# Optimization experiments

Hardware: AMD Instinct MI355X
Metric: run time of the kernel (lower is better)

The kernel has to match this reference:

```python
import jax, jax.numpy as jnp
from jax import lax

D_MODEL = 1024
BATCH = 2
SEQ = 16384
DEPTH = 2
DEC_BATCH = 32
DEC_SEQ = 64
PAST_LEN = 1024

CHUNK = 64
N_MEM = 256
EPS = 1e-6
MLA_HEADS = 8
Q_RANK = 256
KV_RANK = 128
NOPE_DIM = 64
ROPE_DIM = 32
QK_DIM = NOPE_DIM + ROPE_DIM
V_DIM = 64
ROPE_THETA = 10000.0
MLA_SCALE = QK_DIM ** -0.5
Q_BLOCK = 128
ML_HEADS = 4
ML_DH = 128
ML_WIDTH = ML_HEADS * ML_DH
CONV_W = 4
XA_HEADS = 4
XA_DH = D_MODEL // XA_HEADS
XA_SCALE = XA_DH ** -0.5
D_FF = 4 * D_MODEL
OFF_QA = 0
OFF_KVA = OFF_QA + Q_RANK
OFF_KR = OFF_KVA + KV_RANK
OFF_MQK = OFF_KR + ROPE_DIM
OFF_MV = OFF_MQK + 2 * ML_WIDTH
OFF_MI = OFF_MV + ML_WIDTH
OFF_MF = OFF_MI + ML_HEADS
OFF_MO = OFF_MF + ML_HEADS
IN_COLS = OFF_MO + ML_WIDTH


f32 = jnp.float32


def rmsnorm(x, g):
    x32 = x.astype(f32)
    y = x32 * lax.rsqrt(jnp.mean(x32 * x32, axis=-1, keepdims=True) + EPS)
    return (y * g.astype(f32)).astype(x.dtype)


def apply_rope(x, pos):
    half = ROPE_DIM // 2
    inv_freq = ROPE_THETA ** (-jnp.arange(half, dtype=f32) / half)
    ang = pos.astype(f32)[:, None] * inv_freq[None, :]
    ang = ang.reshape(ang.shape[:1] + (1,) * (x.ndim - 3) + (half,))
    cos, sin = jnp.cos(ang), jnp.sin(ang)
    x32 = x.astype(f32)
    x1, x2 = x32[..., :half], x32[..., half:]
    return jnp.concatenate([x1 * cos - x2 * sin, x1 * sin + x2 * cos], axis=-1).astype(x.dtype)


def causal_conv(x, buf, w, b):
    S = x.shape[1]
    xp = jnp.concatenate([buf.astype(x.dtype), x], axis=1)
    y = b + sum(xp[:, j:j + S] * w[j] for j in range(CONV_W))
    return jax.nn.silu(y), xp[:, S:]


def softmax_attend(q, k, v, mask, scale):
    s = jnp.einsum('bqhd,bkhd->bhqk', q.astype(f32), k.astype(f32)) * scale
    if mask is not None:
        s = jnp.where(mask, s, -jnp.inf)
    p = jax.nn.softmax(s, axis=-1)
    return jnp.einsum('bhqk,bkhd->bqhd', p, v.astype(f32)).astype(v.dtype)


def split_projections(p, pos, conv_buf, P):
    B, S, _ = p.shape
    q_lat = rmsnorm(p[..., OFF_QA:OFF_KVA], P['g_qa'])
    q = (q_lat @ P['w_q_up']).reshape(B, S, MLA_HEADS, QK_DIM)
    q = jnp.concatenate([q[..., :NOPE_DIM], apply_rope(q[..., NOPE_DIM:], pos)], axis=-1)
    q = rmsnorm(q, P['g_qnorm'])
    c_kv = rmsnorm(p[..., OFF_KVA:OFF_KR], P['g_kva'])
    k_rope = apply_rope(p[..., OFF_KR:OFF_MQK], pos)
    qk, new_buf = causal_conv(p[..., OFF_MQK:OFF_MV], conv_buf, P['w_conv'], P['b_conv'])
    mq = qk[..., :ML_WIDTH].reshape(B, S, ML_HEADS, ML_DH)
    mk = qk[..., ML_WIDTH:].reshape(B, S, ML_HEADS, ML_DH) * (ML_DH ** -0.5)
    mv = p[..., OFF_MV:OFF_MI].reshape(B, S, ML_HEADS, ML_DH)
    ig = (p[..., OFF_MI:OFF_MF] + P['b_igate']).astype(f32)
    logf = jax.nn.log_sigmoid((p[..., OFF_MF:OFF_MO] + P['b_fgate']).astype(f32))
    og = jax.nn.sigmoid(p[..., OFF_MO:IN_COLS])
    return q, c_kv, k_rope, mq, mk, mv, ig, logf, og, new_buf


def mla_kv(c_kv, k_rope, P):
    B, T, _ = c_kv.shape
    kv = (c_kv @ P['w_kv_up']).reshape(B, T, MLA_HEADS, NOPE_DIM + V_DIM)
    k_r = jnp.broadcast_to(k_rope[:, :, None, :], (B, T, MLA_HEADS, ROPE_DIM))
    k = rmsnorm(jnp.concatenate([kv[..., :NOPE_DIM], k_r], axis=-1), P['g_knorm'])
    return k, kv[..., NOPE_DIM:]


def mla_prompt(q, k, v):
    B, S = q.shape[:2]
    nb = S // Q_BLOCK
    qb = jnp.moveaxis(q.reshape(B, nb, Q_BLOCK, MLA_HEADS, QK_DIM), 1, 0)
    k_chunk = jnp.arange(S) // CHUNK

    def block(args):
        qi, bi = args
        q_chunk = (bi * Q_BLOCK + jnp.arange(Q_BLOCK)) // CHUNK
        mask = k_chunk[None, :] <= q_chunk[:, None]
        return softmax_attend(qi, k, v, mask, MLA_SCALE)

    o = lax.map(block, (qb, jnp.arange(nb)))
    return jnp.moveaxis(o, 0, 1).reshape(B, S, MLA_HEADS * V_DIM)


def mlstm_chunk(state, q, k, v, ig, logf):
    C, n, m = state
    q, k, v = (jnp.swapaxes(a, 1, 2) for a in (q, k, v))
    ig, logf = jnp.swapaxes(ig, 1, 2), jnp.swapaxes(logf, 1, 2)
    L = q.shape[2]
    b = jnp.cumsum(logf, axis=-1)
    causal = jnp.tril(jnp.ones((L, L), dtype=bool))
    d = jnp.where(causal, b[..., :, None] - b[..., None, :] + ig[..., None, :], -jnp.inf)
    inter = b + m[..., None]
    m_t = jnp.maximum(inter, jnp.max(d, axis=-1))
    w = jnp.exp(d - m_t[..., None])
    a_inter = jnp.exp(inter - m_t)
    sqk = jnp.einsum('bhtd,bhsd->bhts', q, k) * w
    num = a_inter[..., None] * jnp.einsum('bhtd,bhde->bhte', q, C) + jnp.einsum('bhts,bhse->bhte', sqk, v)
    qn = a_inter * jnp.einsum('bhtd,bhd->bht', q, n) + jnp.sum(sqk, axis=-1)
    h = num / jnp.maximum(jnp.abs(qn), jnp.exp(-m_t))[..., None]
    b_last = b[..., -1]
    m_end = m_t[..., -1]
    decay = jnp.exp(b_last + m - m_end)
    wk = jnp.exp(b_last[..., None] - b + ig - m_end[..., None])
    C_new = decay[..., None, None] * C + jnp.einsum('bhs,bhsd,bhse->bhde', wk, k, v)
    n_new = decay[..., None] * n + jnp.einsum('bhs,bhsd->bhd', wk, k)
    return jnp.swapaxes(h, 1, 2), (C_new, n_new, m_end)


def mlstm_prompt(mq, mk, mv, ig, logf):
    B, S = mq.shape[:2]
    nc = S // CHUNK

    def to_chunks(a):
        return jnp.moveaxis(a.astype(f32).reshape((B, nc, CHUNK) + a.shape[2:]), 1, 0)

    init = (jnp.zeros((B, ML_HEADS, ML_DH, ML_DH), f32),
            jnp.zeros((B, ML_HEADS, ML_DH), f32),
            jnp.zeros((B, ML_HEADS), f32))

    def step(carry, xs):
        h, carry = mlstm_chunk(carry, *xs)
        return carry, h

    st, h = lax.scan(step, init, tuple(to_chunks(a) for a in (mq, mk, mv, ig, logf)))
    return jnp.moveaxis(h, 0, 1).reshape(B, S, ML_HEADS, ML_DH), st


def mem_kv(mem, P):
    B = mem.shape[0]
    hm = rmsnorm(mem, P['g_mem'])
    k = rmsnorm((hm @ P['w_xk']).reshape(B, N_MEM, XA_HEADS, XA_DH), P['g_xk'])
    v = (hm @ P['w_xv']).reshape(B, N_MEM, XA_HEADS, XA_DH)
    return k, v


def run_layer(x, pos, conv_buf, mlstm_state, past_ckv, past_krope, mem_k, mem_v, P, prompt):
    B, S, _ = x.shape
    p = rmsnorm(x, P['g_mix']) @ P['w_in']
    q, c_kv, k_rope, mq, mk, mv, ig, logf, og, new_buf = split_projections(p, pos, conv_buf, P)
    if prompt:
        k, v = mla_kv(c_kv, k_rope, P)
        a = mla_prompt(q, k, v)
        hm, st = mlstm_prompt(mq, mk, mv, ig, logf)
    else:
        k, v = mla_kv(jnp.concatenate([past_ckv.astype(c_kv.dtype), c_kv], axis=1),
                      jnp.concatenate([past_krope.astype(k_rope.dtype), k_rope], axis=1), P)
        a = softmax_attend(q, k, v, None, MLA_SCALE).reshape(B, S, MLA_HEADS * V_DIM)
        hm, st = mlstm_chunk(tuple(s.astype(f32) for s in mlstm_state),
                             mq.astype(f32), mk.astype(f32), mv.astype(f32), ig, logf)
    hm = rmsnorm(hm.astype(x.dtype), P['g_mhead']).reshape(B, S, ML_WIDTH) * og
    x = x + jnp.concatenate([a, hm], axis=-1) @ P['w_out']
    hx = rmsnorm(x, P['g_xattn'])
    qx = rmsnorm((hx @ P['w_xq']).reshape(B, S, XA_HEADS, XA_DH), P['g_xq'])
    ox = softmax_attend(qx, mem_k, mem_v, None, XA_SCALE).reshape(B, S, D_MODEL)
    x = x + ox @ P['w_xo']
    hf = rmsnorm(x, P['g_mlp'])
    x = x + jnp.square(jax.nn.relu(hf @ P['w_ff1'])) @ P['w_ff2']
    C, n, m = st
    return x, (c_kv, k_rope, C, n, m, new_buf)


def setup_inputs(seed: int = 0) -> dict:
    key = jax.random.key(seed)
    ks = iter(jax.random.split(key, 64))
    L = DEPTH

    def nrm(shape, scale=1.0):
        return jax.random.normal(next(ks), shape, f32) * scale

    def gain(shape):
        return 1.0 + nrm(shape, 0.01)

    return {
        'x_prompt': nrm((BATCH, SEQ, D_MODEL)),
        'x_sample': nrm((DEC_BATCH, DEC_SEQ, D_MODEL)),
        'cache_mla_ckv': nrm((L, DEC_BATCH, PAST_LEN, KV_RANK)),
        'cache_mla_krope': nrm((L, DEC_BATCH, PAST_LEN, ROPE_DIM)),
        'state_mlstm_C': nrm((L, DEC_BATCH, ML_HEADS, ML_DH, ML_DH), 0.05),
        'state_mlstm_n': nrm((L, DEC_BATCH, ML_HEADS, ML_DH), 0.5),
        'state_mlstm_m': nrm((L, DEC_BATCH, ML_HEADS), 0.5),
        'state_mlstm_conv': nrm((L, DEC_BATCH, CONV_W - 1, 2 * ML_WIDTH)),
        'cache_mem_k': nrm((L, DEC_BATCH, N_MEM, XA_HEADS, XA_DH)),
        'cache_mem_v': nrm((L, DEC_BATCH, N_MEM, XA_HEADS, XA_DH)),
        'mem_prompt': nrm((BATCH, N_MEM, D_MODEL)),
        'g_mix': gain((L, D_MODEL)),
        'w_in': nrm((L, D_MODEL, IN_COLS), D_MODEL ** -0.5),
        'g_qa': gain((L, Q_RANK)),
        'w_q_up': nrm((L, Q_RANK, MLA_HEADS * QK_DIM), Q_RANK ** -0.5),
        'g_qnorm': gain((L, QK_DIM)),
        'g_kva': gain((L, KV_RANK)),
        'w_kv_up': nrm((L, KV_RANK, MLA_HEADS * (NOPE_DIM + V_DIM)), KV_RANK ** -0.5),
        'g_knorm': gain((L, QK_DIM)),
        'w_conv': nrm((L, CONV_W, 2 * ML_WIDTH), 0.5),
        'b_conv': nrm((L, 2 * ML_WIDTH), 0.02),
        'b_igate': nrm((L, ML_HEADS), 0.1),
        'b_fgate': jnp.linspace(3.0, 6.0, ML_HEADS, dtype=f32)[None, :] + nrm((L, ML_HEADS), 0.01),
        'g_mhead': gain((L, ML_HEADS, ML_DH)),
        'w_out': nrm((L, D_MODEL, D_MODEL), D_MODEL ** -0.5),
        'g_xattn': gain((L, D_MODEL)),
        'g_mem': gain((L, D_MODEL)),
        'w_xq': nrm((L, D_MODEL, D_MODEL), D_MODEL ** -0.5),
        'w_xk': nrm((L, D_MODEL, D_MODEL), D_MODEL ** -0.5),
        'w_xv': nrm((L, D_MODEL, D_MODEL), D_MODEL ** -0.5),
        'g_xq': gain((L, XA_DH)),
        'g_xk': gain((L, XA_DH)),
        'w_xo': nrm((L, D_MODEL, D_MODEL), D_MODEL ** -0.5),
        'g_mlp': gain((L, D_MODEL)),
        'w_ff1': nrm((L, D_MODEL, D_FF), D_MODEL ** -0.5),
        'w_ff2': nrm((L, D_FF, D_MODEL), D_FF ** -0.5),
    }


def reference(x_prompt, x_sample, cache_mla_ckv, cache_mla_krope, state_mlstm_C, state_mlstm_n,
              state_mlstm_m, state_mlstm_conv, cache_mem_k, cache_mem_v, mem_prompt,
              g_mix, w_in, g_qa, w_q_up, g_qnorm, g_kva, w_kv_up, g_knorm, w_conv, b_conv,
              b_igate, b_fgate, g_mhead, w_out, g_xattn, g_mem, w_xq, w_xk, w_xv, g_xq, g_xk,
# ... rest of the reference not shown
```

## Files before the change

### kernel.hip

```cpp
#include <hip/hip_runtime.h>
#include <hip/hip_cooperative_groups.h>
#include <stdint.h>
#include <stdio.h>
namespace cg = cooperative_groups;

typedef unsigned short u16;
typedef short bf16x8 __attribute__((ext_vector_type(8)));
typedef short s16x4 __attribute__((ext_vector_type(4)));
typedef float f32x16 __attribute__((ext_vector_type(16)));
typedef __bf16 bfv2 __attribute__((ext_vector_type(2)));
typedef float fv2 __attribute__((ext_vector_type(2)));
typedef unsigned u32x4 __attribute__((ext_vector_type(4)));
#define DI __device__ __forceinline__
#define MFMA(a, b, c) __builtin_amdgcn_mfma_f32_32x32x16_bf16((a), (b), (c), 0, 0, 0)

constexpr int NP = 32768;
constexpr int NS = 2048;
constexpr int NTOK = NP + NS;
constexpr int NROWS = NP + 32 * 1088;
constexpr int INC = 2472;
constexpr float EPS = 1e-6f;
constexpr float LOG2E = 1.4426950408889634f;
constexpr int NITEM = 2048 + 128;
constexpr int LDA = 1088;
// ... 489 lines not shown
    if (QREG) {
#pragma unroll
      for (int ks = 0; ks < KS; ks++) qf[QREG ? ks : 0] = *(const bf16x8*)(Qrow + ks * 16 + h * 8);
    }
    if (QNORM) {
      float ss = 0.f;
#pragma unroll
      for (int ks = 0; ks < KS; ks++) {
        bf16x8 qq = QREG ? qf[QREG ? ks : 0] : *(const bf16x8*)(Qrow + ks * 16 + h * 8);
#pragma unroll
        for (int j = 0; j < 8; j++) { float v = bf2f((u16)qq[j]); ss += v * v; }
      }
      ss = xhalf_sum(ss);
      rqs = rsqrtf(ss * (1.f / DQK) + EPS);
    }
  } else if (QREG) {
#pragma unroll
    for (int ks = 0; ks < KS; ks++)
#pragma unroll
      for (int j = 0; j < 8; j++) qf[QREG ? ks : 0][j] = 0;
  }
  f32x16 o[NE];
#pragma unroll
  for (int et = 0; et < NE; et++)
#pragma unroll
    for (int i = 0; i < 16; i++) o[et][i] = 0.f;
  float mrun = 0.f, lrun = 0.f;
  const float rqinv = __builtin_amdgcn_rcpf(rqs);

  u32x4 rk[DB ? NKC : 1], rv[DB ? NVC : 1];
  auto gload = [&](int t) {
#pragma unroll
    for (int i = 0; i < NKC; i++) {
      int id = tid + 256 * i; int row = id / (DQK / 8), ch = id % (DQK / 8);
      u32x4 v = *(const u32x4*)(Kbase + (long)(t * 64 + row) * ldk + ch * 8);
      if (DB) rk[DB ? i : 0] = v; else *(u32x4*)(sK + row * LDK + ch * 8) = v;
    }
#pragma unroll
    for (int i = 0; i < NVC; i++) {
      int id = tid + 256 * i; int row = id >> 3, ch = id & 7;
      u32x4 v = *(const u32x4*)(Vtbase + (long)row * ldv + t * 64 + ch * 8);
      if (DB) rv[DB ? i : 0] = v; else *(u32x4*)(sV + row * LDV + ch * 8) = v;
    }
  };
  auto sstore = [&](int buf) {
#pragma unroll
    for (int i = 0; i < NKC; i++) { int id = tid + 256 * i; int row = id / (DQK / 8), ch = id % (DQK / 8); *(u32x4*)(sK + buf * KTILE + row * LDK + ch * 8) = rk[DB ? i : 0]; }
#pragma unroll
    for (int i = 0; i < NVC; i++) { int id = tid + 256 * i; int row = id >> 3, ch = id & 7; *(u32x4*)(sV + buf * VTILE + row * LDV + ch * 8) = rv[DB ? i : 0]; }
  };
  auto compute = [&](int buf) {
    const u16* cK = sK + buf * KTILE + r * LDK + h * 8;
    const u16* cV = sV + buf * VTILE + (e0 + r) * LDV + 4 * h;
    const float sinit = QNORM ? -mrun * rqinv : -mrun;
    f32x16 s[2];
#pragma unroll
    for (int sub = 0; sub < 2; sub++) {
#pragma unroll
      for (int i = 0; i < 16; i++) s[sub][i] = sinit;
#pragma unroll
      for (int ks = 0; ks < KS; ks++) {
        bf16x8 a = *(const bf16x8*)(cK + sub * 32 * LDK + ks * 16);
        bf16x8 qq = QREG ? qf[QREG ? ks : 0] : *(const bf16x8*)(Qrow + ks * 16 + h * 8);
        s[sub] = MFMA(a, qq, s[sub]);
      }
    }
    float mx = -1e30f;
#pragma unroll
    for (int sub = 0; sub < 2; sub++)
#pragma unroll
      for (int i = 0; i < 16; i++) { if (QNORM) s[sub][i] *= rqs; mx = fmaxf(mx, s[sub][i]); }
    mx = xhalf_max(mx);
    if (__any(mx > 8.f)) {
      const float d = fmaxf(mx, 0.f);
      const float alpha = __builtin_amdgcn_exp2f(-d);
      mrun += d;
      lrun *= alpha;
#pragma unroll
      for (int et = 0; et < NE; et++)
#pragma unroll
        for (int i = 0; i < 16; i++) o[et][i] *= alpha;
#pragma unroll
      for (int sub = 0; sub < 2; sub++)
#pragma unroll
        for (int i = 0; i < 16; i++) s[sub][i] -= d;
    }
    float psum = 0.f;
#pragma unroll
    for (int sub = 0; sub < 2; sub++)
#pragma unroll
      for (int i = 0; i < 16; i++) { float pv = __builtin_amdgcn_exp2f(s[sub][i]); s[sub][i] = pv; psum += pv; }
    lrun += psum;
#pragma unroll
    for (int sub = 0; sub < 2; sub++)
#pragma unroll
      for (int st = 0; st < 2; st++) {
        uint4 pp;
        pp.x = pk2(s[sub][8 * st + 0], s[sub][8 * st + 1]); pp.y = pk2(s[sub][8 * st + 2], s[sub][8 * st + 3]);
        pp.z = pk2(s[sub][8 * st + 4], s[sub][8 * st + 5]); pp.w = pk2(s[sub][8 * st + 6], s[sub][8 * st + 7]);
        bf16x8 pb = __builtin_bit_cast(bf16x8, pp);
#pragma unroll
        for (int et = 0; et < NE; et++) {
          bf16x8 a;
          if (VPERM) {
            a = *(const bf16x8*)(sV + buf * VTILE + (e0 + et * 32 + r) * LDV + sub * 32 + st * 16 + 8 * h);
          } else {
            const u16* vp = cV + et * 32 * LDV + sub * 32 + st * 16;
            s16x4 lo = *(const s16x4*)vp;
            s16x4 hi = *(const s16x4*)(vp + 8);
            a = __builtin_shufflevector(lo, hi, 0, 1, 2, 3, 4, 5, 6, 7);
          }
          o[et] = MFMA(a, pb, o[et]);
        }
      }
  };

  __syncthreads();
  if (DB) {
    gload(0);
    sstore(0);
    __syncthreads();
    for (int t = 0; t < ntb; t++) {
      const bool more = (t + 1 < ntb);
      if (more) gload(t + 1);
      __builtin_amdgcn_sched_barrier(0);
      if (wave_active && t < ntw) { __builtin_amdgcn_s_setprio(1); compute(t & 1); __builtin_amdgcn_s_setprio(0); }
      if (more) sstore((t + 1) & 1);
      __syncthreads();
    }
  } else {
    for (int t = 0; t < ntb; t++) {
      if (t > 0) __syncthreads();
      gload(t);
      __syncthreads();
      if (wave_active && t < ntw) compute(0);
    }
    __syncthreads();
  }
  if (wave_active) {
    float lt = xhalf_sum(lrun);
    float inv = __builtin_amdgcn_rcpf(lt);
#pragma unroll
    for (int et = 0; et < NE; et++)
#pragma unroll
      for (int g = 0; g < 4; g++) {
        uint2 v;
        v.x = pk2(o[et][4 * g + 0] * inv, o[et][4 * g + 1] * inv);
        v.y = pk2(o[et][4 * g + 2] * inv, o[et][4 * g + 3] * inv);
        *(uint2*)(Orow + et * 32 + 8 * g + 4 * h) = v;
      }
  }
}

DI void norm_row_wave(const float* src, u16* dst, int lane) {
  float4 v[4]; float ss = 0.f;
#pragma unroll
  for (int i = 0; i < 4; i++) { v[i] = *(const float4*)(src + i * 256 + lane * 4); ss += v[i].x * v[i].x + v[i].y * v[i].y + v[i].z * v[i].z + v[i].w * v[i].w; }
  ss = wave_sum(ss);
  float rr = rsqrtf(ss * (1.f / 1024.f) + EPS);
#pragma unroll
  for (int i = 0; i < 4; i++) {
    uint2 o; o.x = pk2(v[i].x * rr, v[i].y * rr); o.y = pk2(v[i].z * rr, v[i].w * rr);
    *(uint2*)(dst + i * 256 + lane * 4) = o;
  }
}

DI void phase_norm(const Params& p, int l) {
  const int lane = tidx() & 63, w = tidx() >> 6;
  u16* act = wsb(p, WS_ACT);
  for (int t = blockIdx.x * 4 + w; t < NTOK; t += gridDim.x * 4) norm_row_wave(xrow(p, l, t), act + (size_t)t * LDA, lane);
}

DI void wtile(const float* src, const float* gain, int K, int N, u16* dst, int ldd, int k0, int n0, char* smem) {
  u16* T = (u16*)smem;
  const int tid = tidx();
  __syncthreads();
  {
    const int nn = tid & 63, kk0 = tid >> 6;
    const int n = n0 + nn;
#pragma unroll 4
    for (int i = 0; i < 16; i++) {
      int kk = kk0 + 4 * i;
      float v = 0.f;
      if (n < N) { v = src[(size_t)(k0 + kk) * N + n]; if (gain) v *= gain[k0 + kk]; }
      T[nn * 72 + kk] = f2bf(v);
    }
  }
  __syncthreads();
  {
    const int nn = tid >> 2, kq = tid & 3;
    const uint4* s = (const uint4*)(T + nn * 72 + kq * 16);
    uint4* d = (uint4*)(dst + (size_t)(n0 + nn) * ldd + k0 + kq * 16);
    d[0] = s[0]; d[1] = s[1];
  }
}

DI void phase_prep(const Params& p, char* smem) {
  const int tid = tidx(), lane = tid & 63, w = tid >> 6;
  for (int t = blockIdx.x; t < 2 * 4048; t += gridDim.x) {
    int l = t / 4048, u = t % 4048;
    const float* src; const float* gain = nullptr; int K, N, Npad; size_t doff; int ldd = LDW;
    if (u < 640) { src = p.w_in + (size_t)l * 1024 * INC; gain = p.g_mix + l * 1024; K = 1024; N = INC; Npad = 2560; doff = W_IN; }
    else if (u < 688) { u -= 640; src = p.w_q_up + (size_t)l * 256 * 768; gain = p.g_qa + l * 256; K = 256; N = 768; Npad = 768; doff = W_Q; ldd = LDWQ; }
    else if (u < 720) { u -= 688; src = p.w_kv_up + (size_t)l * 128 * 1024; K = 128; N = 1024; Npad = 1024; doff = W_KV; ldd = LDWKV; }
    else if (u < 976) { u -= 720; src = p.w_out + (size_t)l * 1048576; K = 1024; N = 1024; Npad = 1024; doff = W_OUT; }
    else if (u < 1232) { u -= 976; src = p.w_xq + (size_t)l * 1048576; gain = p.g_xattn + l * 1024; K = 1024; N = 1024; Npad = 1024; doff = W_XQ; }
    else if (u < 1488) { u -= 1232; src = p.w_xk + (size_t)l * 1048576; gain = p.g_mem + l * 1024; K = 1024; N = 1024; Npad = 1024; doff = W_XK; }
    else if (u < 1744) { u -= 1488; src = p.w_xv + (size_t)l * 1048576; gain = p.g_mem + l * 1024; K = 1024; N = 1024; Npad = 1024; doff = W_XV; }
    else if (u < 2000) { u -= 1744; src = p.w_xo + (size_t)l * 1048576; K = 1024; N = 1024; Npad = 1024; doff = W_XO; }
    else if (u < 3024) { u -= 2000; src = p.w_ff1 + (size_t)l * 4194304; gain = p.g_mlp + l * 1024; K = 1024; N = 4096; Npad = 4096; doff = W_FF1; }
    else { u -= 3024; src = p.w_ff2 + (size_t)l * 4194304; K = 4096; N = 1024; Npad = 1024; doff = W_FF2; ldd = LDW2; }
    int nt = Npad / 64;
    int kt = u / nt, ntile = u % nt;
    wtile(src, gain, K, N, wsb(p, WS_W) + (size_t)l * W_LAYER + doff, ldd, kt * 64, ntile * 64, smem);
  }
  float2* tab = (float2*)(p.ws + WS_ROPE);
  for (int t = blockIdx.x; t < 1024; t += gridDim.x) {
    int idx = t * 256 + tid; int pos = idx >> 4, i = idx & 15;
    float inv_freq = __builtin_amdgcn_exp2f(-(float)i * 0.830482023721841f);
    float ang = (float)pos * inv_freq;
    double rev = (double)ang * 0.15915494309189535;
    rev -= rint(rev);
    float fr = (float)rev;
    tab[idx] = make_float2(__builtin_amdgcn_cosf(fr), __builtin_amdgcn_sinf(fr));
  }
  u16* hm = wsb(p, WS_HM);
  for (int t = blockIdx.x * 4 + w; t < 512; t += gridDim.x * 4) norm_row_wave(p.mem_prompt + (size_t)t * 1024, hm + (size_t)t * LDA, lane);
  phase_norm(p, 0);
}

template <class Epi>
DI void phase_gemm128(const Sched& sc, const u16* A, long lda, const u16* Bt, long ldb, int K, int MT, int NT, int SN, char* smem, const Epi& epi);
DI void phase_inproj(const Params& p, const Sched& sc, int l, char* smem) {
  const u16* W = wsb(p, WS_W) + (size_t)l * W_LAYER;
  {
    EpiStoreBf16 epi{wsb(p, WS_BIG + B_P), INC, INC, wsf(p, WS_GATES)};
    phase_gemm128(sc, wsb(p, WS_ACT), LDA, W + W_IN, LDW, 1024, 272, 20, 4, smem, epi);
  }
  if (l == 0) {
    for (int u = blockIdx.x; u < 128; u += gridDim.x) {
      int l2 = u >> 6, which = (u >> 5) & 1, mt = (u >> 3) & 3, nt = u & 7;
      const u16* W2 = wsb(p, WS_W) + (size_t)l2 * W_LAYER + (which ? W_XV : W_XK);
      EpiF32 epi{p.out + (which ? O_PMEMV : O_PMEMK) + (size_t)l2 * 524288, 1024};
      gemm_tile<2, 2>(wsb(p, WS_HM), LDA, W2, LDW, 1024, mt * 128, nt * 128, smem, epi);
    }
  }
}

DI void post_token(const Params& p, int l, int tok, int lane) {
  const u16* pr = wsb(p, WS_BIG + B_P) + (size_t)tok * INC;
  {
    uint2 q4 = *(const uint2*)(pr + lane * 4);
    float a = bflo(q4.x), b = bfhi(q4.x), c = bflo(q4.y), d = bfhi(q4.y);
    float ss = wave_sum(a * a + b * b + c * c + d * d);
    if (lane == 0) wsf(p, WS_RQ)[tok] = rsqrtf(ss * (1.f / 256.f) + EPS);
  }
  const bool prompt = tok < NP;
  int b, s, row, pos; float* ckv_out; float* kr_out;
  if (prompt) {
    b = tok >> 14; s = tok & 16383; row = tok; pos = s;
    ckv_out = p.out + O_PCKV + ((size_t)(l * 2 + b) * 16384 + s) * 128;
    kr_out = p.out + O_PKROPE + ((size_t)(l * 2 + b) * 16384 + s) * 32;
  } else {
    int t2 = tok - NP; b = t2 >> 6; s = t2 & 63; row = NP + b * 1088 + 1024 + s; pos = 1024 + s;
    ckv_out = p.out + O_SCKV + ((size_t)(l * 32 + b) * 64 + s) * 128;
    kr_out = p.out + O_SKROPE + ((size_t)(l * 32 + b) * 64 + s) * 32;
  }
  {
    unsigned c2 = *(const unsigned*)(pr + 256 + lane * 2);
    float c0 = bflo(c2), c1 = bfhi(c2);
    float ss = wave_sum(c0 * c0 + c1 * c1);
    float rr = rsqrtf(ss * (1.f / 128.f) + EPS);
    float o0 = c0 * rr * p.g_kva[l * 128 + lane * 2], o1 = c1 * rr * p.g_kva[l * 128 + lane * 2 + 1];
    *(float2*)(ckv_out + lane * 2) = make_float2(o0, o1);
    *(unsigned*)(wsb(p, WS_CKV) + (size_t)row * 128 + lane * 2) = pk2(o0, o1);
  }
  if (lane < 16) {
    float x1 = bf2f(pr[384 + lane]), x2 = bf2f(pr[400 + lane]);
    float2 cs = ((const float2*)(p.ws + WS_ROPE))[(size_t)pos * 16 + lane];
    float o1 = x1 * cs.x - x2 * cs.y, o2 = x1 * cs.y + x2 * cs.x;
    kr_out[lane] = o1; kr_out[16 + lane] = o2;
    float* ka = wsf(p, WS_KROPE) + (size_t)row * 32;
    ka[lane] = o1; ka[16 + lane] = o2;
  }
  const int S = prompt ? 16384 : 64;
  if (s >= S - 3) {
    int j = s - (S - 3);
    float* dst = prompt ? p.out + O_PCONV + ((size_t)(l * 2 + b) * 3 + j) * 1024 : p.out + O_SCONV + ((size_t)(l * 32 + b) * 3 + j) * 1024;
#pragma unroll 4
    for (int i = 0; i < 16; i++) dst[lane + 64 * i] = bf2f(pr[416 + lane + 64 * i]);
  }
}

DI void post_past(const Params& p, int l, int pi, int lane) {
  int b = pi >> 10, t = pi & 1023;
  size_t row = (size_t)NP + b * 1088 + t;
  const float* src = p.cache_ckv + ((size_t)(l * 32 + b) * 1024 + t) * 128;
  float2 v = *(const float2*)(src + lane * 2);
  *(unsigned*)(wsb(p, WS_CKV) + row * 128 + lane * 2) = pk2(v.x, v.y);
  if (lane < 32) wsf(p, WS_KROPE)[row * 32 + lane] = p.cache_krope[((size_t)(l * 32 + b) * 1024 + t) * 32 + lane];
}

struct ChunkInfo { int tok0, b, h, chain, has_prev, sample; };
DI ChunkInfo chunk_info(int item) {
  ChunkInfo ci;
  if (item < 2048) {
// ... 324 lines not shown
#pragma unroll
    for (int i = 0; i < 16; i++) {
      int t = tq * 32 + crow(i, h);
      sH[t * 132 + (eb + et) * 32 + r] = (sa[t] * a1[et][i] + a2[et][i]) * sinv[t];
    }
  __syncthreads();
  {
    const int t = tid >> 2, part = tid & 3;
    const float* hr = sH + t * 132 + part * 32;
    float ss = 0.f;
#pragma unroll 8
    for (int j = 0; j < 32; j++) ss += hr[j] * hr[j];
    ss += __shfl_xor(ss, 1); ss += __shfl_xor(ss, 2);
    const float rr = rsqrtf(ss * (1.f / 128.f) + EPS);
    const int tok = ci.tok0 + t;
    const u16* og = wsb(p, WS_BIG + B_P) + (size_t)tok * INC + 1960 + ci.h * 128 + part * 32;
    const float* gm = p.g_mhead + (size_t)l * 512 + ci.h * 128 + part * 32;
    u16* o = wsb(p, WS_ACT) + (size_t)tok * LDA + 512 + ci.h * 128 + part * 32;
#pragma unroll
    for (int c8 = 0; c8 < 4; c8++) {
      float gv[8], x[8];
      unpack8(*(const uint4*)(og + c8 * 8), gv);
#pragma unroll
      for (int j = 0; j < 8; j++) x[j] = hr[c8 * 8 + j] * rr * gm[c8 * 8 + j] * __builtin_amdgcn_rcpf(1.f + __expf(-gv[j]));
      *(uint4*)(o + c8 * 8) = pack8(x);
    }
  }
}

DI void xkv_item(const Params& p, int l, int item, char* smem) {
  const int tid = tidx();
  const int kg = item & 3, hh = (item >> 2) & 3, bidx = item >> 4;
  u16* T = (u16*)smem;
  __syncthreads();
  const int key = tid >> 2, qt = tid & 3;
  const int mem = kg * 64 + key;
  const bool prompt = bidx < 2;
  float* kp; const float* vp;
  if (prompt) {
    kp = p.out + O_PMEMK + (((size_t)(l * 2 + bidx) * 256 + mem) * 4 + hh) * 256 + qt * 64;
    vp = p.out + O_PMEMV + (((size_t)(l * 2 + bidx) * 256 + mem) * 4 + hh) * 256 + qt * 64;
  } else {
    kp = (float*)(p.cache_mem_k + (((size_t)(l * 32 + bidx - 2) * 256 + mem) * 4 + hh) * 256 + qt * 64);
    vp = p.cache_mem_v + (((size_t)(l * 32 + bidx - 2) * 256 + mem) * 4 + hh) * 256 + qt * 64;
  }
  float rr = 1.f;
  if (prompt) {
    float ss = 0.f;
#pragma unroll 4
    for (int j = 0; j < 16; j++) { float4 v = *(const float4*)(kp + j * 4); ss += v.x * v.x + v.y * v.y + v.z * v.z + v.w * v.w; }
    ss += __shfl_xor(ss, 1); ss += __shfl_xor(ss, 2);
    rr = rsqrtf(ss * (1.f / 256.f) + EPS);
  }
  const float* gk = p.g_xk + l * 256 + qt * 64;
  const float* gq = p.g_xq + l * 256 + qt * 64;
  u16* xk = wsb(p, WS_BIG + B_XK) + ((size_t)(bidx * 4 + hh) * 256 + mem) * 256 + qt * 64;
#pragma unroll 2
  for (int c8 = 0; c8 < 8; c8++) {
    float4 a = *(const float4*)(kp + c8 * 8), b = *(const float4*)(kp + c8 * 8 + 4);
    float x[8] = {a.x, a.y, a.z, a.w, b.x, b.y, b.z, b.w};
    if (prompt) {
#pragma unroll
      for (int j = 0; j < 8; j++) x[j] = x[j] * rr * gk[c8 * 8 + j];
      *(float4*)(kp + c8 * 8) = make_float4(x[0], x[1], x[2], x[3]);
      *(float4*)(kp + c8 * 8 + 4) = make_float4(x[4], x[5], x[6], x[7]);
    }
#pragma unroll
    for (int j = 0; j < 8; j++) x[j] = x[j] * gq[c8 * 8 + j] * (0.0625f * LOG2E);
    *(uint4*)(xk + c8 * 8) = pack8(x);
    float4 va = *(const float4*)(vp + c8 * 8), vb = *(const float4*)(vp + c8 * 8 + 4);
    float y[8] = {va.x, va.y, va.z, va.w, vb.x, vb.y, vb.z, vb.w};
    *(uint4*)(T + key * 264 + qt * 64 + c8 * 8) = pack8(y);
  }
  __syncthreads();
  {
    const int e = tid;
    u16* xv = wsb(p, WS_BIG + B_XVT) + ((size_t)(bidx * 4 + hh) * 256 + e) * LDXV + kg * 64;
#pragma unroll 2
    for (int oct = 0; oct < 8; oct++) {
      uint4 v;
      const int kb = 16 * (oct >> 1) + 4 * (oct & 1);
      v.x = (unsigned)T[(kb + 0) * 264 + e] | ((unsigned)T[(kb + 1) * 264 + e] << 16);
      v.y = (unsigned)T[(kb + 2) * 264 + e] | ((unsigned)T[(kb + 3) * 264 + e] << 16);
      v.z = (unsigned)T[(kb + 8) * 264 + e] | ((unsigned)T[(kb + 9) * 264 + e] << 16);
      v.w = (unsigned)T[(kb + 10) * 264 + e] | ((unsigned)T[(kb + 11) * 264 + e] << 16);
      *(uint4*)(xv + oct * 8) = v;
    }
  }
}

DI void phase_C2(const Params& p, int l, char* smem) {
  for (int t = blockIdx.x; t < 544; t += gridDim.x) xkv_item(p, l, t, smem);
}
DI void phase_C1(const Params& p, int l, char* smem) {
  const int lane = tidx() & 63, w = tidx() >> 6;
  for (int t = blockIdx.x; t < NITEM; t += gridDim.x) mlstm_m1(p, l, t, smem);
  for (int t = blockIdx.x * 4 + w; t < NTOK + 32768; t += gridDim.x * 4) {
    if (t < NTOK) post_token(p, l, t, lane); else post_past(p, l, t - NTOK, lane);
  }
}

DI void phase_D(const Params& p, int l, char* smem) {
  const int n_scan = 256 + 4096;
  const int n_q = 544 * 4;
  const u16* W = wsb(p, WS_W) + (size_t)l * W_LAYER;
  for (int t = blockIdx.x; t < n_scan + n_q; t += gridDim.x) {
    if (t < n_scan) mlstm_m2(p, l, t, smem);
    else {
      int u = t - n_scan; int mt = u >> 2, nt = u & 3;
      EpiQ epi{wsb(p, WS_BIG + B_Q), wsf(p, WS_RQ), (const float2*)(p.ws + WS_ROPE), p.g_qnorm + l * 96};
      gemm_tile<1, 3>(wsb(p, WS_BIG + B_P), INC, W + W_Q, LDWQ, 256, mt * 64, nt * 192, smem, epi);
    }
  }
}

DI void phase_E(const Params& p, int l, char* smem) {
  for (int t = blockIdx.x; t < NITEM; t += gridDim.x) mlstm_m3(p, l, t, smem);
}

DI void phase_F(const Params& p, int l, char* smem) {
  const u16* W = wsb(p, WS_W) + (size_t)l * W_LAYER;
  for (int t = blockIdx.x; t < 528 * 8; t += gridDim.x) {
    int mt = t >> 3, nt = t & 7;
    EpiKV epi{wsb(p, WS_BIG + B_K), wsb(p, WS_BIG + B_VT), wsf(p, WS_KROPE), p.g_knorm + l * 96};
    gemm_tile<2, 2>(wsb(p, WS_CKV), 128, W + W_KV, LDWKV, 128, mt * 128, nt * 128, smem, epi);
  }
}

DI void phase_G(const Params& p, const Sched& sc, char* smem) {
  const int G = gridDim.x, j = blockIdx.x;
  const int lane = tidx() & 63, w = tidx() >> 6, r = lane & 31;
  const int NIT = 2048 + 256;
  const u16* qb = wsb(p, WS_BIG + B_Q);
  const u16* Kb = wsb(p, WS_BIG + B_K);
  const u16* Vt = wsb(p, WS_BIG + B_VT);
  u16* act = wsb(p, WS_ACT);
  auto run_prompt = [&](int bh, int bi) {
    int b = bh >> 3, hd = bh & 7;
    int tok = b * 16384 + bi * 128 + w * 32 + r;
    flash_item<96, 2, 64, true, false, true, true>(qb + (size_t)tok * 768 + hd * 96, true, 2 * bi + 2, 2 * bi + 1 + (w >> 1),
                                             Kb + ((size_t)hd * NROWS + b * 16384) * 96, 96, Vt + (size_t)hd * 64 * LDVT + b * 16384, LDVT, 0,
                                             act + (size_t)tok * LDA + hd * 64, smem);
  };
  auto run_sample = [&](int u) {
    int b = u >> 3, hd = u & 7;
    int tok = NP + b * 64 + (w & 1) * 32 + r;
    size_t row0 = (size_t)NP + b * 1088;
    flash_item<96, 2, 64, true, false, true, true>(qb + (size_t)tok * 768 + hd * 96, w < 2, 17, 17, Kb + ((size_t)hd * NROWS + row0) * 96, 96,
                                             Vt + (size_t)hd * 64 * LDVT + row0, LDVT, 0, act + (size_t)tok * LDA + hd * 64, smem);
  };
  if (sc.ok) {
    const int xg = sc.xg, xi = sc.xi;
    for (int pass = 0; pass < 2; pass++) {
      const int bh = xg + 8 * pass;
      run_prompt(bh, xi);
      run_prompt(bh, 127 - xi);
    }
    if ((j & 1) == 0) run_sample(j >> 1);
  } else {
    for (int k = 0; k * G < NIT; k++) {
      int it = (k & 1) ? (k * G + (G - 1 - j)) : (k * G + j);
      if (it >= NIT) continue;
      if (it < 2048) run_prompt(it & 15, 127 - (it >> 4)); else run_sample(it - 2048);
    }
  }
}

DI void xattn_item(const u16* Qtile  , const u16* Kbase, const u16* Vtbase, u16* Otile, char* smem) {
  constexpr int LDQ = 264, LDV = 40;
  u16* sQ = (u16*)smem;
  u16* sK = sQ + 64 * LDQ;
  u16* sV = sK + 32 * LDQ;
  const int tid = tidx(), lane = tid & 63, w = tid >> 6, r = lane & 31, h = lane >> 5;
  const int qrow = 32 * (w & 1) + r, e0 = 128 * (w >> 1);
  u32x4 rk[4], rv[4];
  auto gload = [&](int t) {
#pragma unroll
    for (int i = 0; i < 4; i++) {
      int id = tid + 256 * i;
      rk[i] = *(const u32x4*)(Kbase + (long)(t * 32 + (id >> 5)) * 256 + (id & 31) * 8);
      rv[i] = *(const u32x4*)(Vtbase + (long)(id >> 2) * LDXV + t * 32 + (id & 3) * 8);
    }
  };
  auto sstore = [&]() {
#pragma unroll
    for (int i = 0; i < 4; i++) {
      int id = tid + 256 * i;
      *(u32x4*)(sK + (id >> 5) * LDQ + (id & 31) * 8) = rk[i];
      *(u32x4*)(sV + (id >> 2) * LDV + (id & 3) * 8) = rv[i];
    }
  };
  __syncthreads();
  gload(0);
#pragma unroll
  for (int i = 0; i < 8; i++) {
    int id = tid + 256 * i;
    *(u32x4*)(sQ + (id >> 5) * LDQ + (id & 31) * 8) = *(const u32x4*)(Qtile + (long)(id >> 5) * LDA + (id & 31) * 8);
  }
  sstore();
  __syncthreads();
  float rqs;
  {
    float ss = 0.f;
#pragma unroll
    for (int ks = 0; ks < 16; ks++) {
      bf16x8 qq = *(const bf16x8*)(sQ + qrow * LDQ + ks * 16 + h * 8);
#pragma unroll
      for (int j = 0; j < 8; j++) { float v = bf2f((u16)qq[j]); ss += v * v; }
    }
    ss = xhalf_sum(ss);
    rqs = rsqrtf(ss * (1.f / 256.f) + EPS);
  }
  const float rqinv = __builtin_amdgcn_rcpf(rqs);
  f32x16 o[4];
#pragma unroll
  for (int et = 0; et < 4; et++)
#pragma unroll
    for (int i = 0; i < 16; i++) o[et][i] = 0.f;
  float mrun = 0.f, lrun = 0.f;
  for (int t = 0; t < 8; t++) {
    if (t + 1 < 8) gload(t + 1);
    __builtin_amdgcn_sched_barrier(0);
    __builtin_amdgcn_s_setprio(1);
    {
      f32x16 s;
      const float sinit = -mrun * rqinv;
#pragma unroll
      for (int i = 0; i < 16; i++) s[i] = sinit;
#pragma unroll
      for (int ks = 0; ks < 16; ks++) {
        bf16x8 a = *(const bf16x8*)(sK + r * LDQ + ks * 16 + h * 8);
        bf16x8 b = *(const bf16x8*)(sQ + qrow * LDQ + ks * 16 + h * 8);
        s = MFMA(a, b, s);
      }
      float mx = -1e30f;
#pragma unroll
      for (int i = 0; i < 16; i++) { s[i] *= rqs; mx = fmaxf(mx, s[i]); }
      mx = xhalf_max(mx);
      if (__any(mx > 8.f)) {
        const float d = fmaxf(mx, 0.f);
        const float alpha = __builtin_amdgcn_exp2f(-d);
        mrun += d;
        lrun *= alpha;
#pragma unroll
        for (int et = 0; et < 4; et++)
#pragma unroll
          for (int i = 0; i < 16; i++) o[et][i] *= alpha;
#pragma unroll
        for (int i = 0; i < 16; i++) s[i] -= d;
      }
      float psum = 0.f;
#pragma unroll
      for (int i = 0; i < 16; i++) { float pv = __builtin_amdgcn_exp2f(s[i]); s[i] = pv; psum += pv; }
      lrun += psum;
#pragma unroll
      for (int st = 0; st < 2; st++) {
        uint4 pp;
        pp.x = pk2(s[8 * st + 0], s[8 * st + 1]); pp.y = pk2(s[8 * st + 2], s[8 * st + 3]);
        pp.z = pk2(s[8 * st + 4], s[8 * st + 5]); pp.w = pk2(s[8 * st + 6], s[8 * st + 7]);
        bf16x8 pb = __builtin_bit_cast(bf16x8, pp);
#pragma unroll
        for (int et = 0; et < 4; et++) {
          bf16x8 a = *(const bf16x8*)(sV + (e0 + et * 32 + r) * LDV + st * 16 + 8 * h);
          o[et] = MFMA(a, pb, o[et]);
        }
      }
    }
    __builtin_amdgcn_s_setprio(0);
    __builtin_amdgcn_sched_barrier(0);
    __syncthreads();
    if (t + 1 < 8) { sstore(); __syncthreads(); }
  }
  {
    float lt = xhalf_sum(lrun);
    float inv = __builtin_amdgcn_rcpf(lt);
    u16* Orow = Otile + (long)qrow * LDA + e0;
#pragma unroll
    for (int et = 0; et < 4; et++)
#pragma unroll
      for (int g = 0; g < 4; g++) {
        uint2 v;
        v.x = pk2(o[et][4 * g + 0] * inv, o[et][4 * g + 1] * inv);
        v.y = pk2(o[et][4 * g + 2] * inv, o[et][4 * g + 3] * inv);
        *(uint2*)(Orow + et * 32 + 8 * g + 4 * h) = v;
      }
  }
}

DI void phase_K(const Params& p, char* smem) {
  const int lane = tidx() & 63, w = tidx() >> 6, r = lane & 31;
  const u16* qx = wsb(p, WS_BIG + B_QX);
  u16* act = wsb(p, WS_ACT);
  for (int t = blockIdx.x; t < 2176; t += gridDim.x) {
    int bidx, hh, tok0;
    if (t < 2048) { bidx = t >> 10; hh = (t >> 8) & 3; tok0 = bidx * 16384 + (t & 255) * 64; }
    else { int u = t - 2048; bidx = 2 + (u >> 2); hh = u & 3; tok0 = NP + (u >> 2) * 64; }
    const u16* Kb = wsb(p, WS_BIG + B_XK) + (size_t)(bidx * 4 + hh) * 65536;
    const u16* Vt = wsb(p, WS_BIG + B_XVT) + (size_t)(bidx * 4 + hh) * 256 * LDXV;
    xattn_item(qx + (size_t)tok0 * LDA + hh * 256, Kb, Vt, act + (size_t)tok0 * LDA + hh * 256, smem);
  }
  (void)lane; (void)w; (void)r;
}

template <class Epi>
DI void phase_gemm128(const Sched& sc, const u16* A, long lda, const u16* Bt, long ldb, int K, int MT, int NT, int SN, char* smem, const Epi& epi) {
  if (sc.ok) {
    const int xg = sc.xg, xi = sc.xi;
    const int SM = 64 / SN;
    const int sng = NT / SN, smg = MT / SM;
// ... 110 lines not shown
```

Before: 6.592 ms.

## Use 64-query-per-wave flash attention tiles for prompt MLA path

Adds a flash attention variant in which each wave handles 64 query rows (two 32-row halves) against 64-key tiles, so every K/V fragment read from shared memory feeds two MFMAs. The prompt attention work is remapped to 256-token blocks, processed as one block per pass with mirrored block indices for causal load balance. The aim is to cut LDS traffic and per-tile overhead per query row, at the cost of higher register pressure and coarser work items.

```diff
diff --git a/kernel.hip b/kernel.hip
--- a/kernel.hip
+++ b/kernel.hip
@@ -665,6 +665,133 @@
   }
 }
 
+DI void flash_item64(const u16* Qbase  , int ntb, int ntw, const u16* Kbase, const u16* Vtbase,
+                     u16* Obase  , char* smem) {
+  constexpr int LDK = 104, LDV = 72, KS = 6, KTILE = 64 * LDK, VTILE = 64 * LDV;
+  u16* sK = (u16*)smem;
+  u16* sV = sK + 2 * KTILE;
+  const int tid = tidx(), lane = tid & 63, r = lane & 31, h = lane >> 5;
+  bf16x8 qf[2][KS];
+#pragma unroll
+  for (int qh = 0; qh < 2; qh++)
+#pragma unroll
+    for (int ks = 0; ks < KS; ks++) qf[qh][ks] = *(const bf16x8*)(Qbase + (long)(qh * 32 + r) * 768 + ks * 16 + h * 8);
+  f32x16 o[2][2];
+#pragma unroll
+  for (int qh = 0; qh < 2; qh++)
+#pragma unroll
+    for (int et = 0; et < 2; et++)
+#pragma unroll
+      for (int i = 0; i < 16; i++) o[qh][et][i] = 0.f;
+  float mrun[2] = {0.f, 0.f}, lrun[2] = {0.f, 0.f};
+  u32x4 rk[3], rv[2];
+  auto gload = [&](int t) {
+#pragma unroll
+    for (int i = 0; i < 3; i++) { int id = tid + 256 * i; int row = id / 12, ch = id % 12; rk[i] = *(const u32x4*)(Kbase + (long)(t * 64 + row) * 96 + ch * 8); }
+#pragma unroll
+    for (int i = 0; i < 2; i++) { int id = tid + 256 * i; int row = id >> 3, ch = id & 7; rv[i] = *(const u32x4*)(Vtbase + (long)row * LDVT + t * 64 + ch * 8); }
+  };
+  auto sstore = [&](int buf) {
+#pragma unroll
+    for (int i = 0; i < 3; i++) { int id = tid + 256 * i; int row = id / 12, ch = id % 12; *(u32x4*)(sK + buf * KTILE + row * LDK + ch * 8) = rk[i]; }
+#pragma unroll
+    for (int i = 0; i < 2; i++) { int id = tid + 256 * i; int row = id >> 3, ch = id & 7; *(u32x4*)(sV + buf * VTILE + row * LDV + ch * 8) = rv[i]; }
+  };
+  auto compute = [&](int buf) {
+    const u16* cK = sK + buf * KTILE + r * LDK + h * 8;
+    const u16* cV = sV + buf * VTILE + r * LDV + 8 * h;
+    f32x16 s[2][2];
+#pragma unroll
+    for (int sub = 0; sub < 2; sub++)
+#pragma unroll
+      for (int qh = 0; qh < 2; qh++)
+#pragma unroll
+        for (int i = 0; i < 16; i++) s[sub][qh][i] = -mrun[qh];
+#pragma unroll
+    for (int sub = 0; sub < 2; sub++)
+#pragma unroll
+      for (int ks = 0; ks < KS; ks++) {
+        bf16x8 a = *(const bf16x8*)(cK + sub * 32 * LDK + ks * 16);
+        s[sub][0] = MFMA(a, qf[0][ks], s[sub][0]);
+        s[sub][1] = MFMA(a, qf[1][ks], s[sub][1]);
+      }
+#pragma unroll
+    for (int qh = 0; qh < 2; qh++) {
+      float mx = -1e30f;
+#pragma unroll
+      for (int sub = 0; sub < 2; sub++)
+#pragma unroll
+        for (int i = 0; i < 16; i++) mx = fmaxf(mx, s[sub][qh][i]);
+      mx = xhalf_max(mx);
+      if (__any(mx > 8.f)) {
+        const float d = fmaxf(mx, 0.f);
+        const float alpha = __builtin_amdgcn_exp2f(-d);
+        mrun[qh] += d;
+        lrun[qh] *= alpha;
+#pragma unroll
+        for (int et = 0; et < 2; et++)
+#pragma unroll
+          for (int i = 0; i < 16; i++) o[qh][et][i] *= alpha;
+#pragma unroll
+        for (int sub = 0; sub < 2; sub++)
+#pragma unroll
+          for (int i = 0; i < 16; i++) s[sub][qh][i] -= d;
+      }
+      float psum = 0.f;
+#pragma unroll
+      for (int sub = 0; sub < 2; sub++)
+#pragma unroll
+        for (int i = 0; i < 16; i++) { float pv = __builtin_amdgcn_exp2f(s[sub][qh][i]); s[sub][qh][i] = pv; psum += pv; }
+      lrun[qh] += psum;
+    }
+#pragma unroll
+    for (int sub = 0; sub < 2; sub++)
+#pragma unroll
+      for (int st = 0; st < 2; st++) {
+        bf16x8 pb[2];
+#pragma unroll
+        for (int qh = 0; qh < 2; qh++) {
+          uint4 pp;
+          pp.x = pk2(s[sub][qh][8 * st + 0], s[sub][qh][8 * st + 1]); pp.y = pk2(s[sub][qh][8 * st + 2], s[sub][qh][8 * st + 3]);
+          pp.z = pk2(s[sub][qh][8 * st + 4], s[sub][qh][8 * st + 5]); pp.w = pk2(s[sub][qh][8 * st + 6], s[sub][qh][8 * st + 7]);
+          pb[qh] = __builtin_bit_cast(bf16x8, pp);
+        }
+#pragma unroll
+        for (int et = 0; et < 2; et++) {
+          bf16x8 a = *(const bf16x8*)(cV + et * 32 * LDV + sub * 32 + st * 16);
+          o[0][et] = MFMA(a, pb[0], o[0][et]);
+          o[1][et] = MFMA(a, pb[1], o[1][et]);
+        }
+      }
+  };
+  __syncthreads();
+  gload(0);
+  sstore(0);
+  __syncthreads();
+  for (int t = 0; t < ntb; t++) {
+    const bool more = (t + 1 < ntb);
+    if (more) gload(t + 1);
+    __builtin_amdgcn_sched_barrier(0);
+    if (t < ntw) { __builtin_amdgcn_s_setprio(1); compute(t & 1); __builtin_amdgcn_s_setprio(0); }
+    if (more) sstore((t + 1) & 1);
+    __syncthreads();
+  }
+#pragma unroll
+  for (int qh = 0; qh < 2; qh++) {
+    const float inv = __builtin_amdgcn_rcpf(xhalf_sum(lrun[qh]));
+    u16* Orow = Obase + (long)(qh * 32 + r) * LDA;
+#pragma unroll
+    for (int et = 0; et < 2; et++)
+#pragma unroll
+      for (int g = 0; g < 4; g++) {
+        uint2 v;
+        v.x = pk2(o[qh][et][4 * g + 0] * inv, o[qh][et][4 * g + 1] * inv);
+        v.y = pk2(o[qh][et][4 * g + 2] * inv, o[qh][et][4 * g + 3] * inv);
+        *(uint2*)(Orow + et * 32 + 8 * g + 4 * h) = v;
+      }
+  }
+}
+
 DI void norm_row_wave(const float* src, u16* dst, int lane) {
   float4 v[4]; float ss = 0.f;
 #pragma unroll
@@ -1295,9 +1422,11 @@
   if (sc.ok) {
     const int xg = sc.xg, xi = sc.xi;
     for (int pass = 0; pass < 2; pass++) {
-      const int bh = xg + 8 * pass;
-      run_prompt(bh, xi);
-      run_prompt(bh, 127 - xi);
+      const int bh = xg + 8 * pass, b = bh >> 3, hd = bh & 7;
+      const int bi = pass ? 63 - xi : xi;
+      const int tok0 = b * 16384 + bi * 256 + w * 64;
+      flash_item64(qb + (size_t)tok0 * 768 + hd * 96, 4 * bi + 4, 4 * bi + w + 1, Kb + ((size_t)hd * NROWS + b * 16384) * 96,
+                   Vt + (size_t)hd * 64 * LDVT + b * 16384, act + (size_t)tok0 * LDA + hd * 64, smem);
     }
     if ((j & 1) == 0) run_sample(j >> 1);
   } else {
```

Result: no change. 6.483 ms (-1.7%).
